# Kernel optimization log

Measured on AMD Instinct MI355X. Metric: run time of the kernel, lower is better.

The kernel has to match this reference:

```python
import jax, jax.numpy as jnp
from jax import lax

D_MODEL = 1024
BATCH = 8
SEQ = 8192
DEPTH = 2
DEC_BATCH = 32
DEC_SEQ = 16
PAST_LEN = 2048

CHUNK = 64
D_FF = 2816
EPS = 1e-6
F_MIN = 1e-30
POOL_WINDOWS = (2, 4, 8, 16)
POOL_GROUPS = 4
POOL_GROUP_DIM = 64
POOL_DIM = POOL_GROUPS * POOL_GROUP_DIM
POOL_HIST = max(POOL_WINDOWS) - 1
LRU_BLOCKS = 4
LRU_BLOCK_DIM = 64
LRU_DIM = LRU_BLOCKS * LRU_BLOCK_DIM
CONV_WIDTH = 4
LRU_C = 8.0
HG_HEADS = 4
HG_KDIM = 128
HG_VDIM = 128
HG_FDIM = HG_HEADS * HG_KDIM
HG_IDIM = HG_HEADS * HG_VDIM
MIX_DIM = POOL_DIM + LRU_DIM + HG_IDIM
IN_DIM = POOL_DIM + 2 * LRU_DIM + 2 * HG_FDIM + 2 * HG_IDIM
SPLITS = [POOL_DIM, POOL_DIM + LRU_DIM, POOL_DIM + 2 * LRU_DIM,
          POOL_DIM + 2 * LRU_DIM + HG_FDIM, POOL_DIM + 2 * LRU_DIM + 2 * HG_FDIM,
          POOL_DIM + 2 * LRU_DIM + 2 * HG_FDIM + HG_IDIM]


def rms_norm(x, g):
    xf = x.astype(jnp.float32)
    y = xf * lax.rsqrt(jnp.mean(xf * xf, axis=-1, keepdims=True) + EPS)
    return (y * g.astype(jnp.float32)).astype(x.dtype)


def swiglu(x, w_gate, w_up, w_down):
    return (jax.nn.silu(x @ w_gate) * (x @ w_up)) @ w_down


def pool_mixer(u, hist, pos0, w, scale):
    B, T, _ = u.shape
    up = jnp.concatenate([hist.astype(u.dtype), u], axis=1)
    cs = jnp.cumsum(up.astype(jnp.float32), axis=1)
    cs = jnp.concatenate([jnp.zeros((B, 1, POOL_DIM), jnp.float32), cs], axis=1)
    pos = pos0 + jnp.arange(T)
    end = cs[:, POOL_HIST + 1:]
    means = []
    for gi, win in enumerate(POOL_WINDOWS):
        sl = slice(gi * POOL_GROUP_DIM, (gi + 1) * POOL_GROUP_DIM)
        start = cs[:, POOL_HIST + 1 - win:POOL_HIST + 1 - win + T, sl]
        cnt = jnp.minimum(win, pos + 1).astype(jnp.float32)[None, :, None]
        means.append((end[..., sl] - start) / cnt)
    pooled = (jnp.concatenate(means, axis=-1) - u.astype(jnp.float32)).astype(u.dtype)
    pg = pooled.reshape(B, T, POOL_GROUPS, POOL_GROUP_DIM)
    y = jnp.einsum('btgc,gcd->btgd', pg, w).reshape(B, T, POOL_DIM) * scale
    return y, up[:, -POOL_HIST:]


def rglru_mixer(xb, gb, conv_hist, h0, pos0, conv_w, conv_b, w_a, b_a, w_x, b_x, lam):
    B, T, _ = xb.shape
    xp = jnp.concatenate([conv_hist.astype(xb.dtype), xb], axis=1)
    conv = jnp.broadcast_to(conv_b, (B, T, LRU_DIM)).astype(xb.dtype)
    for k in range(CONV_WIDTH):
        conv = conv + xp[:, k:k + T] * conv_w[k]
    xc = conv.reshape(B, T, LRU_BLOCKS, LRU_BLOCK_DIM)
    r = jax.nn.sigmoid(jnp.einsum('btgc,gcd->btgd', xc, w_a).reshape(B, T, LRU_DIM) + b_a)
    i = jax.nn.sigmoid(jnp.einsum('btgc,gcd->btgd', xc, w_x).reshape(B, T, LRU_DIM) + b_x)
    log_a = -LRU_C * jax.nn.softplus(-lam.astype(jnp.float32)) * r.astype(jnp.float32)
    a = jnp.exp(log_a)
    mult = jnp.sqrt(jnp.maximum(-jnp.expm1(2.0 * log_a), 0.0))
    pos = pos0 + jnp.arange(T)
    mult = jnp.where((pos == 0)[None, :, None], 1.0, mult)
    bterm = mult * (i * conv).astype(jnp.float32)
    bterm = bterm.at[:, 0].add(a[:, 0] * h0.astype(jnp.float32))

    def combine(left, right):
        a1, b1 = left
        a2, b2 = right
        return a1 * a2, a2 * b1 + b2

    _, h = lax.associative_scan(combine, (a, bterm), axis=1)
    y = (h * jax.nn.gelu(gb.astype(jnp.float32))).astype(xb.dtype)
    return y, xp[:, -(CONV_WIDTH - 1):], h[:, -1].astype(h0.dtype)


def hgrn2_mixer(q, fz, v, g, S0, lb, norm_g):
    B, T, _ = q.shape
    lb = lb.astype(jnp.float32)
    zf = fz.astype(jnp.float32)
    f = lb + (1.0 - lb) * jax.nn.sigmoid(zf)
    log_f = jnp.log(jnp.maximum(f, F_MIN))
    k = (1.0 - lb) * jax.nn.sigmoid(-zf)
    qf = jax.nn.silu(q.astype(jnp.float32))
    vf = v.astype(jnp.float32)
    n_chunks = -(-T // CHUNK)
    pad = n_chunks * CHUNK - T

    def to_chunks(t, dh):
        t = jnp.pad(t, ((0, 0), (0, pad), (0, 0)))
        return t.reshape(B, n_chunks, CHUNK, HG_HEADS, dh).transpose(1, 0, 3, 2, 4)

    qc, kc, fc = to_chunks(qf, HG_KDIM), to_chunks(k, HG_KDIM), to_chunks(log_f, HG_KDIM)
    vc = to_chunks(vf, HG_VDIM)
    causal = jnp.tril(jnp.ones((CHUNK, CHUNK), bool))[:, :, None]

    def step(S, inp):
        qb, kb, lfb, vb = inp
        b = jnp.cumsum(lfb, axis=-2)
        diff = b[..., :, None, :] - b[..., None, :, :]
        decay = jnp.where(causal, jnp.exp(jnp.where(causal, diff, 0.0)), 0.0)
        att = jnp.einsum('bhtk,bhsk,bhtsk->bhts', qb, kb, decay)
        o = jnp.einsum('bhts,bhsv->bhtv', att, vb) + jnp.einsum('bhtk,bhkv->bhtv', qb * jnp.exp(b), S)
        b_last = b[..., -1:, :]
        S_new = jnp.exp(b_last[..., 0, :])[..., None] * S + jnp.einsum(
            'bhsk,bhsv->bhkv', kb * jnp.exp(b_last - b), vb)
        return S_new, o

    S, o = lax.scan(step, S0.astype(jnp.float32), (qc, kc, fc, vc))
    o = o.transpose(1, 0, 3, 2, 4).reshape(B, n_chunks * CHUNK, HG_HEADS, HG_VDIM)[:, :T]
    o = o * lax.rsqrt(jnp.mean(o * o, axis=-1, keepdims=True) + EPS)
    o = o * norm_g.astype(jnp.float32).reshape(HG_HEADS, HG_VDIM)
    o = o.reshape(B, T, HG_IDIM) * jax.nn.silu(g.astype(jnp.float32))
    return o.astype(q.dtype), S.astype(S0.dtype)


def layer(x, pos0, pool_hist, conv_hist, h0, S0, lb, w):
    h = rms_norm(x, w['ffn1_norm'])
    x = x + 0.5 * swiglu(h, w['ffn1_w_gate'], w['ffn1_w_up'], w['ffn1_w_down'])
    h = rms_norm(x, w['mix_norm'])
    z = h @ w['w_in']
    u_a, xb, gb, q, fz, v, g = jnp.split(z, SPLITS, axis=-1)
    ya, new_pool = pool_mixer(u_a, pool_hist, pos0, w['pool_w'], w['pool_scale'])
    yb, new_conv, new_h = rglru_mixer(xb, gb, conv_hist, h0, pos0, w['conv_w'], w['conv_b'],
                                      w['lru_w_a'], w['lru_b_a'], w['lru_w_x'], w['lru_b_x'], w['lru_lambda'])
    yc, new_S = hgrn2_mixer(q, fz, v, g, S0, lb, w['hgrn_norm'])
    x = x + jnp.concatenate([ya, yb, yc], axis=-1) @ w['w_out']
    h = rms_norm(x, w['ffn2_norm'])
    x = x + 0.5 * swiglu(h, w['ffn2_w_gate'], w['ffn2_w_up'], w['ffn2_w_down'])
    return x, new_pool, new_conv, new_h, new_S


def setup_inputs(seed: int = 0) -> dict:
    key = jax.random.key(seed)
    ks = jax.random.split(key, 32)
    f32 = jnp.float32
    L = DEPTH

    def nrm(k, shape, scale):
        return scale * jax.random.normal(k, shape, f32)

    u = jax.random.uniform(ks[21], (L, LRU_DIM), f32, 0.9, 0.999)
    s = u ** (1.0 / LRU_C)
    lru_lambda = jnp.log(s) - jnp.log1p(-s)
    return {
        'x_prompt': nrm(ks[0], (BATCH, SEQ, D_MODEL), 1.0),
        'x_sample': nrm(ks[1], (DEC_BATCH, DEC_SEQ, D_MODEL), 1.0),
        'state_pool': nrm(ks[2], (L, DEC_BATCH, POOL_HIST, POOL_DIM), 1.0),
        'state_conv': nrm(ks[3], (L, DEC_BATCH, CONV_WIDTH - 1, LRU_DIM), 1.0),
        'state_lru': nrm(ks[4], (L, DEC_BATCH, LRU_DIM), 0.5),
        'state_hgrn': nrm(ks[5], (L, DEC_BATCH, HG_HEADS, HG_KDIM, HG_VDIM), 0.5),
        'ffn1_norm': 1.0 + nrm(ks[6], (L, D_MODEL), 0.02),
        'ffn1_w_gate': nrm(ks[7], (L, D_MODEL, D_FF), D_MODEL ** -0.5),
        'ffn1_w_up': nrm(ks[8], (L, D_MODEL, D_FF), D_MODEL ** -0.5),
        'ffn1_w_down': nrm(ks[9], (L, D_FF, D_MODEL), D_FF ** -0.5),
        'mix_norm': 1.0 + nrm(ks[10], (L, D_MODEL), 0.02),
        'w_in': nrm(ks[11], (L, D_MODEL, IN_DIM), D_MODEL ** -0.5),
        'pool_w': nrm(ks[12], (L, POOL_GROUPS, POOL_GROUP_DIM, POOL_GROUP_DIM), POOL_GROUP_DIM ** -0.5),
        'pool_scale': 1.0 + nrm(ks[13], (L, POOL_DIM), 0.02),
        'conv_w': nrm(ks[14], (L, CONV_WIDTH, LRU_DIM), CONV_WIDTH ** -0.5),
        'conv_b': nrm(ks[15], (L, LRU_DIM), 0.01),
        'lru_w_a': nrm(ks[16], (L, LRU_BLOCKS, LRU_BLOCK_DIM, LRU_BLOCK_DIM), LRU_BLOCK_DIM ** -0.5),
        'lru_b_a': nrm(ks[17], (L, LRU_DIM), 0.01),
        'lru_w_x': nrm(ks[18], (L, LRU_BLOCKS, LRU_BLOCK_DIM, LRU_BLOCK_DIM), LRU_BLOCK_DIM ** -0.5),
        'lru_b_x': nrm(ks[19], (L, LRU_DIM), 0.01),
        'lru_lambda': lru_lambda,
        'hgrn_lb_logits': nrm(ks[20], (L, HG_FDIM), 1.0),
        'hgrn_norm': 1.0 + nrm(ks[22], (L, HG_IDIM), 0.02),
        'w_out': nrm(ks[23], (L, MIX_DIM, D_MODEL), MIX_DIM ** -0.5),
        'ffn2_norm': 1.0 + nrm(ks[24], (L, D_MODEL), 0.02),
        'ffn2_w_gate': nrm(ks[25], (L, D_MODEL, D_FF), D_MODEL ** -0.5),
        'ffn2_w_up': nrm(ks[26], (L, D_MODEL, D_FF), D_MODEL ** -0.5),
        'ffn2_w_down': nrm(ks[27], (L, D_FF, D_MODEL), D_FF ** -0.5),
        'final_norm': 1.0 + nrm(ks[28], (D_MODEL,), 0.02),
    }


def reference(x_prompt, x_sample, state_pool, state_conv, state_lru, state_hgrn,
              ffn1_norm, ffn1_w_gate, ffn1_w_up, ffn1_w_down, mix_norm, w_in,
              pool_w, pool_scale, conv_w, conv_b, lru_w_a, lru_b_a, lru_w_x, lru_b_x, lru_lambda,
              hgrn_lb_logits, hgrn_norm, w_out, ffn2_norm, ffn2_w_gate, ffn2_w_up, ffn2_w_down,
              final_norm):
    lb_p = jax.nn.softmax(hgrn_lb_logits.astype(jnp.float32), axis=0)
    lower_bounds = jnp.maximum(jnp.cumsum(lb_p, axis=0) - lb_p[0], 0.0)

    def params(l):
        return {'ffn1_norm': ffn1_norm[l], 'ffn1_w_gate': ffn1_w_gate[l], 'ffn1_w_up': ffn1_w_up[l],
                'ffn1_w_down': ffn1_w_down[l], 'mix_norm': mix_norm[l], 'w_in': w_in[l],
                'pool_w': pool_w[l], 'pool_scale': pool_scale[l], 'conv_w': conv_w[l], 'conv_b': conv_b[l],
                'lru_w_a': lru_w_a[l], 'lru_b_a': lru_b_a[l], 'lru_w_x': lru_w_x[l], 'lru_b_x': lru_b_x[l],
                'lru_lambda': lru_lambda[l], 'hgrn_norm': hgrn_norm[l], 'w_out': w_out[l],
                'ffn2_norm': ffn2_norm[l], 'ffn2_w_gate': ffn2_w_gate[l], 'ffn2_w_up': ffn2_w_up[l],
                'ffn2_w_down': ffn2_w_down[l]}

    def run(x, pos0, pool, conv, lru, hg):
        pools, convs, lrus, hgs = [], [], [], []
        for l in range(DEPTH):
            x, sp, sc, sl, sh = layer(x, pos0, pool[l], conv[l], lru[l], hg[l], lower_bounds[l], params(l))
            pools.append(sp)
            convs.append(sc)
            lrus.append(sl)
            hgs.append(sh)
        return (rms_norm(x, final_norm), jnp.stack(pools), jnp.stack(convs),
                jnp.stack(lrus), jnp.stack(hgs))

    bp = x_prompt.shape[0]
    dt = x_prompt.dtype
    zero_pool = jnp.zeros((DEPTH, bp, POOL_HIST, POOL_DIM), dt)
# ... rest of the reference not shown
```

## Files before the change

kernel.hip:

```cpp
#include <hip/hip_runtime.h>
#include <hip/hip_cooperative_groups.h>
#include <cstdio>
#include <cstdint>
namespace cg = cooperative_groups;
namespace pg8 {
#define PG8_LAS __attribute__((address_space(3)))
typedef unsigned short bf16_t;
typedef short bf16x8 __attribute__((ext_vector_type(8)));
typedef float f32x4 __attribute__((ext_vector_type(4)));
typedef unsigned u32x4 __attribute__((ext_vector_type(4)));
constexpr int BM = 256, BK = 64, HALF = 128, HTB = HALF * BK * 2  , STAGE_BYTES = 8 * HTB, NXCD = 8, WGM = 8;

__host__ __device__ __forceinline__ int lds_byte(int r, int c) { const int st = (r >> 4) * 2 + (c >> 5), rr = r & 15, cc = c & 31, ob = rr * 64 + cc * 2; return st * 1024 + (ob ^ (((ob >> 9) & 1) << 5)); }
__host__ __device__ __forceinline__ void stage_rc(int b, int& R, int& C) { const int st = b / 1024, sb = b % 1024, swz = sb ^ (((sb >> 9) & 1) << 5); R = (st >> 1) * 16 + swz / 64; C = (st & 1) * 32 + (swz % 64) / 2; }
__host__ __device__ __forceinline__ int perm32(int rho) { const int n = rho >> 4, i = rho & 15; return 8 * (i >> 2) + 4 * n + (i & 3); }

constexpr int PART_NT = 4;
struct Unit { int pm, pn, kc; };
struct Gemm { const bf16_t* A; const bf16_t* Bt; int M, N, K; };

struct StaticOrder {
    int nM, nN, nwg, G, c;
    __host__ __device__ void init(int M, int N, int G_, int c_) { nM = M / BM; nN = N / BM; nwg = nM * nN; G = G_; c = c_; }
    __host__ __device__ void map(int L, int& pm, int& pn) const {
// ... 277 lines not shown
    DI void operator()(const f32x4 (&acc)[2][2][4][2], const pg8::Unit& u, int wr, int wc, int fr, int fq) const {
        if (u.kc >= 0) {
            float* pt = part + ((size_t)(((u.pm - MP / 256) * 4 + u.pn) * KSPLIT + u.kc)) * 65536 + (size_t)(wr * 64 + fr) * 256 + wc * 32 + 8 * fq;
#pragma unroll
            for (int ai = 0; ai < 2; ++ai)
#pragma unroll
                for (int m = 0; m < 4; ++m)
#pragma unroll
                    for (int bj = 0; bj < 2; ++bj) { float* q = pt + (size_t)(ai * 128 + m * 16) * 256 + bj * 128; *(f32x4*)q = acc[ai][bj][m][0]; *(f32x4*)(q + 4) = acc[ai][bj][m][1]; }
            return;
        }
        const int row0 = u.pm * 256 + wr * 64 + fr, col0 = u.pn * 256 + wc * 32 + 8 * fq;
#pragma unroll
        for (int ai = 0; ai < 2; ++ai) {
            u32x4 bb[4][2];
#pragma unroll
            for (int m = 0; m < 4; ++m)
#pragma unroll
                for (int bj = 0; bj < 2; ++bj) bb[m][bj] = *(const u32x4*)(XBin + (size_t)(row0 + ai * 128 + m * 16) * D + col0 + bj * 128);
#pragma unroll
            for (int m = 0; m < 4; ++m) {
                const int row = row0 + ai * 128 + m * 16;
                float sq = 0.f;
#pragma unroll
                for (int bj = 0; bj < 2; ++bj) {
                    const int col = col0 + bj * 128;
                    const u32x4 b = bb[m][bj];
                    f32x4 v0, v1;
                    v0[0] = __uint_as_float(b.x << 16) + alpha * acc[ai][bj][m][0][0]; v0[1] = __uint_as_float(b.x & 0xffff0000u) + alpha * acc[ai][bj][m][0][1];
                    v0[2] = __uint_as_float(b.y << 16) + alpha * acc[ai][bj][m][0][2]; v0[3] = __uint_as_float(b.y & 0xffff0000u) + alpha * acc[ai][bj][m][0][3];
                    v1[0] = __uint_as_float(b.z << 16) + alpha * acc[ai][bj][m][1][0]; v1[1] = __uint_as_float(b.z & 0xffff0000u) + alpha * acc[ai][bj][m][1][1];
                    v1[2] = __uint_as_float(b.w << 16) + alpha * acc[ai][bj][m][1][2]; v1[3] = __uint_as_float(b.w & 0xffff0000u) + alpha * acc[ai][bj][m][1][3];
                    u32x4 w; w.x = pk2(v0[0], v0[1]); w.y = pk2(v0[2], v0[3]); w.z = pk2(v1[0], v1[1]); w.w = pk2(v1[2], v1[3]);
                    *(u32x4*)(XB + (size_t)row * D + col) = w;
                    const float r0 = __uint_as_float(w.x << 16), r1 = __uint_as_float(w.x & 0xffff0000u), r2 = __uint_as_float(w.y << 16), r3 = __uint_as_float(w.y & 0xffff0000u),
                                r4 = __uint_as_float(w.z << 16), r5 = __uint_as_float(w.z & 0xffff0000u), r6 = __uint_as_float(w.w << 16), r7 = __uint_as_float(w.w & 0xffff0000u);
                    sq += (r0 * r0 + r1 * r1) + (r2 * r2 + r3 * r3) + (r4 * r4 + r5 * r5) + (r6 * r6 + r7 * r7);
                }
                sq += __shfl_xor(sq, 16); sq += __shfl_xor(sq, 32);
                if (fq == 0) ssq[(size_t)row * 16 + u.pn * 4 + wc] = sq;
            }
        }
    }
};

struct DownOrder {
    pg8::StaticOrder so;
    DI void init(int G, int c) { so.init(MP, D, G, c); }
    DI bool next(int i, pg8::Unit& u) const {
        const long L = (long)i * so.G + so.c;
        if (L >= so.nwg + 8 * KSPLIT) return false;
        const bool prompt = L < so.nwg;
        int pm, pn; so.map(prompt ? (int)L : 0, pm, pn);
        const int s = prompt ? 0 : (int)(L - so.nwg), t8 = s / KSPLIT;
        u.pm = prompt ? pm : MP / 256 + (t8 >> 2); u.pn = prompt ? pn : (t8 & 3); u.kc = prompt ? -1 : s - t8 * KSPLIT;
        return true;
    }
    DI void a_ready(const pg8::Unit&) const {}
    DI void done(const pg8::Unit&) const {}
};
DI void down_reduce(const Args& a) {
    int tid_ = threadIdx.x; asm volatile("" : "+v"(tid_));
    const int lane = tid_ & 63, gw = opaque_bid() * 8 + (tid_ >> 6), NGW = opaque_i(gridDim.x * 8);
    const float* part = (const float*)(a.ws + WS_US); bf16* XB = (bf16*)(a.ws + WS_XB); float* SSQ = (float*)(a.ws + WS_SSQ);
    for (int it = gw; it < MS * 4; it += NGW) {
        const int r = it >> 2, pn = it & 3;
        const float* pt = part + ((size_t)(((r >> 8) * 4 + pn) * KSPLIT)) * 65536 + (size_t)(r & 255) * 256 + lane * 4;
        f32x4 sm = (f32x4){0.f, 0.f, 0.f, 0.f};
#pragma unroll
        for (int kc = 0; kc < KSPLIT; ++kc) sm += *(const f32x4*)(pt + (size_t)kc * 65536);
        u32x2* xp = (u32x2*)(XB + (size_t)(MP + r) * D + pn * 256 + lane * 4); const u32x2 b = *xp;
        u32x2 o; o.x = pk2(__uint_as_float(b.x << 16) + 0.5f * sm[0], __uint_as_float(b.x & 0xffff0000u) + 0.5f * sm[1]); o.y = pk2(__uint_as_float(b.y << 16) + 0.5f * sm[2], __uint_as_float(b.y & 0xffff0000u) + 0.5f * sm[3]);
        *xp = o;
        const float r0 = __uint_as_float(o.x << 16), r1 = __uint_as_float(o.x & 0xffff0000u), r2 = __uint_as_float(o.y << 16), r3 = __uint_as_float(o.y & 0xffff0000u);
        const float sq = wave_sum((r0 * r0 + r1 * r1) + (r2 * r2 + r3 * r3));
        if (lane < 4) SSQ[(size_t)(MP + r) * 16 + pn * 4 + lane] = (lane == 0) ? sq : 0.f;
    }
}

DI void transpose_item(const float* W, int N, int Kdst, const float* gain, bf16* WT, int dst_row0, int kdst0, LAS float* scr, int k0, int n0, int lane) {
    {
        const int kr = lane >> 3, nc = (lane & 7) * 4; f32x4 w[8]; float g[8];
#pragma unroll
        for (int i = 0; i < 8; ++i) { const int kk = kr + 8 * i; w[i] = *(const f32x4*)(W + (size_t)(k0 + kk) * N + n0 + nc); g[i] = gain ? gain[k0 + kk] : 1.f; }
#pragma unroll
        for (int i = 0; i < 8; ++i) { const int kk = kr + 8 * i; LAS float* d = scr + kk * 33 + nc; d[0] = w[i][0] * g[i]; d[1] = w[i][1] * g[i]; d[2] = w[i][2] * g[i]; d[3] = w[i][3] * g[i]; }
    }
    LDS_WAIT(); asm volatile("" ::: "memory");
    const int c = lane & 7;
#pragma unroll
    for (int j = 0; j < 4; ++j) { const int n = (lane >> 3) + 8 * j; const LAS float* s = scr + (8 * c) * 33 + n;
        u32x4 o; o.x = pk2(s[0 * 33], s[1 * 33]); o.y = pk2(s[2 * 33], s[3 * 33]); o.z = pk2(s[4 * 33], s[5 * 33]); o.w = pk2(s[6 * 33], s[7 * 33]);
        *(u32x4*)(WT + (size_t)(dst_row0 + n) * Kdst + kdst0 + 8 * c) = o; }
    LDS_WAIT(); asm volatile("" ::: "memory");
}
constexpr int CV_GU = 16 * 88, CV_D = 44 * 32, CV_IN = 16 * 88, CV_OUT = 12 * 32, CV_ST = 2 * CV_GU + CV_D, CV_L = CV_IN + CV_OUT;
DI void conv_items(const Args& a, LAS unsigned char* lds, int lo, int hi, int gw, int NGW, int lane, int wave) {
    unsigned char* ws = a.ws; LAS float* scr = (LAS float*)(lds + wave * 16384);
    for (int it = lo + gw; it < hi; it += NGW) {
        int r = it;
        if (r < 4 * CV_ST) {
            const int st = r / CV_ST; r -= st * CV_ST; const int l = st >> 1, f2 = st & 1;
            const float* gain = a.in[f2 ? 24 : 6] + l * D;
            if (r < 2 * CV_GU) {
                const int up = r >= CV_GU; if (up) r -= CV_GU;
                const float* W = a.in[(f2 ? 25 : 7) + up] + (size_t)l * D * DFF;
                const int kb = r / 88, nb = r % 88, n0 = nb * 32;
                transpose_item(W, DFF, D, gain, (bf16*)(ws + WS_WGU + st * SZ_WGU), (n0 >> 7) * 256 + (n0 & 127) + up * 128, kb * 64, scr, kb * 64, n0, lane);
            } else {
                r -= 2 * CV_GU;
                const float* W = a.in[f2 ? 27 : 9] + (size_t)l * DFF * D;
                const int kb = r / 32, nb = r % 32;
                transpose_item(W, D, DFF, nullptr, (bf16*)(ws + WS_WD + st * SZ_WD), nb * 32, kb * 64, scr, kb * 64, nb * 32, lane);
            }
        } else {
            r -= 4 * CV_ST; const int l = r / CV_L; r -= l * CV_L;
            if (r < CV_IN) {
                const int kb = r / 88, nb = r % 88;
                transpose_item(a.in[11] + (size_t)l * D * INW, INW, D, a.in[10] + l * D, (bf16*)(ws + WS_WIN + l * SZ_WIN), nb * 32, kb * 64, scr, kb * 64, nb * 32, lane);
            } else {
                r -= CV_IN; const int kb = 4 + r / 32, nb = r % 32;
                transpose_item(a.in[23] + (size_t)l * D * D, D, D, nullptr, (bf16*)(ws + WS_WOUT + l * SZ_WOUT), nb * 32, kb * 64, scr, kb * 64, nb * 32, lane);
            }
        }
    }
}
DI void conv_fold(const Args& a, int l, int gt, int NGT) {
    for (int idx = gt; idx < 256 * 1024; idx += NGT) {
        const int n = idx & 1023, k = idx >> 10, g = k >> 6;
        const float* pw = a.in[12] + ((size_t)l * 256 + k) * 64; const float* sc = a.in[13] + l * 256 + g * 64; const float* wo = a.in[23] + (size_t)l * D * D + (size_t)(g * 64) * D + n;
        float s = 0.f;
#pragma unroll 8
        for (int d = 0; d < 64; ++d) s += pw[d] * sc[d] * wo[(size_t)d * D];
        ((bf16*)(a.ws + WS_WOUT + l * SZ_WOUT))[(size_t)n * D + k] = (bf16)f2bf(s);
    }
}
DI void tail_convert(const Args& a, LAS unsigned char* lds, int lo1, int hi1, int lo2, int hi2, int fold_l, int T, int G, int bid) {
    if (bid < T || hi1 <= lo1) return;
    int tid_ = threadIdx.x; asm volatile("" : "+v"(tid_));
    const int tid = tid_, lane = tid & 63, wave = tid >> 6, nb = G - T, b = bid - T;
    conv_items(a, lds, lo1, hi1, b * 8 + wave, nb * 8, lane, wave);
    if (hi2 > lo2) conv_items(a, lds, lo2, hi2, b * 8 + wave, nb * 8, lane, wave);
    if (fold_l >= 0) conv_fold(a, fold_l, b * NT + tid, nb * NT);
}
DI void p0_prologue(const Args& a, LAS unsigned char* lds) {
    int tid_ = threadIdx.x; asm volatile("" : "+v"(tid_));
    const int tid = tid_, lane = tid & 63, wave = tid >> 6;
    const int obid = opaque_bid(); const int gw = obid * 8 + wave, NGW = opaque_i(gridDim.x * 8);
    unsigned char* ws = a.ws;
    conv_items(a, lds, 0, 2 * CV_GU, gw, NGW, lane, wave);
    const int gt = obid * NT + tid, NGT = opaque_i(gridDim.x * NT);
    for (int idx = gt; idx < 2 * 2 * 4 * 4096; idx += NGT) {
        const int c = idx & 63, d = (idx >> 6) & 63, g = (idx >> 12) & 3, gate = (idx >> 14) & 1, l = idx >> 15;
        ((bf16*)(ws + WS_WG))[idx] = (bf16)f2bf(a.in[gate ? 18 : 16][((size_t)(l * 4 + g) * 64 + c) * 64 + d]);
    }
    for (int k = gt; k < 512; k += NGT) {
        const float l0 = a.in[21][k], l1 = a.in[21][512 + k], mx = fmaxf(l0, l1), e0 = fexp(l0 - mx), e1 = fexp(l1 - mx), p0 = e0 / (e0 + e1), p1 = e1 / (e0 + e1);
        float* LB = (float*)(ws + WS_LB); LB[k] = fmaxf(p0 - p0, 0.f); LB[512 + k] = fmaxf((p0 + p1) - p0, 0.f);
    }
    bf16* XB = (bf16*)(ws + WS_XB); float* SSQ = (float*)(ws + WS_SSQ);
    for (int m0 = gw; m0 < M; m0 += 4 * NGW) {
        f32x4 v[4][4];
#pragma unroll
        for (int q = 0; q < 4; ++q) { const int m = (m0 + q * NGW < M) ? m0 + q * NGW : m0;
            const float* xr = (m < MP) ? a.in[0] + (size_t)m * D : a.in[1] + (size_t)(m - MP) * D;
#pragma unroll
            for (int j = 0; j < 4; ++j) v[q][j] = ((const f32x4*)xr)[64 * j + lane]; }
#pragma unroll
        for (int q = 0; q < 4; ++q) { const int m = m0 + q * NGW;
            if (m < M) { float s = 0.f;
#pragma unroll
                for (int j = 0; j < 4; ++j) { u32x2 o; o.x = pk2(v[q][j].x, v[q][j].y); o.y = pk2(v[q][j].z, v[q][j].w); ((u32x2*)(XB + (size_t)m * D))[64 * j + lane] = o;
                    const float r0 = __uint_as_float(o.x << 16), r1 = __uint_as_float(o.x & 0xffff0000u), r2 = __uint_as_float(o.y << 16), r3 = __uint_as_float(o.y & 0xffff0000u);
                    s += (r0 * r0 + r1 * r1) + (r2 * r2 + r3 * r3); }
                s = wave_sum(s);
                if (lane < 16) SSQ[(size_t)m * 16 + lane] = (lane == 0) ? s : 0.f; } }
    }
}

constexpr int L_QT = 0, L_KT = 17408, L_QH = 34816, L_VT = 52224, L_ATT = 70656, L_SEG = 79872, L_RED = 83968;
constexpr int L_CONV = 0, L_XC = 65536, L_ZX = 65536 + 33792;
constexpr int L_ZP = 0;

struct HgPre { unsigned fz[8]; unsigned q[8]; u32x4 v0, v1; };
template <bool M3> DI void hg_load(HgPre& p, const Args& a, int ci, int h, int tid) {
    const Chunk ch = get_chunk(ci); const bf16* Z = (const bf16*)(a.ws + WS_HZ);
    const bf16* zp = Z + (size_t)(ch.row0 + 8 * (tid >> 6)) * INW + h * 128 + 2 * (tid & 63);
#pragma unroll
    for (int i = 0; i < 8; ++i) p.fz[i] = *(const unsigned*)(zp + ZC_F + i * INW);
    if (M3) {
#pragma unroll
        for (int i = 0; i < 8; ++i) p.q[i] = *(const unsigned*)(zp + ZC_Q + i * INW);
    }
    { const u32x4* pv = (const u32x4*)(Z + (size_t)(ch.row0 + (tid & 63)) * INW + ZC_V + h * 128 + (tid >> 6) * 16); p.v0 = pv[0]; p.v1 = pv[1]; }
}
#define HG_LOAD_F()                                                                                                   \
    const int kp = tid & 63, sg = tid >> 6;
#define HG_CUMSUM()                                                                                                   \
    const f32x2 lb2 = *(const f32x2*)(LB + l * 512 + h * 128 + 2 * kp); const float oml0 = 1.f - lb2[0], oml1 = 1.f - lb2[1];   \
    float bc0[8], bc1[8], kk0[8], kk1[8];                                                                             \
    { float run0 = 0.f, run1 = 0.f;                                                                                   \
      _Pragma("unroll") for (int i = 0; i < 8; ++i) { const bool ok = FULL || (8 * sg + i) < ch.nv;                  \
          const float s0 = sigm(__uint_as_float(p.fz[i] << 16)), s1 = sigm(__uint_as_float(p.fz[i] & 0xffff0000u));  \
          const float lf0 = __logf(fmaxf(lb2[0] + oml0 * s0, 1e-30f)), lf1 = __logf(fmaxf(lb2[1] + oml1 * s1, 1e-30f)); \
          run0 += ok ? lf0 : 0.f; run1 += ok ? lf1 : 0.f; bc0[i] = run0; bc1[i] = run1;                               \
          kk0[i] = ok ? oml0 * (1.f - s0) : 0.f; kk1[i] = ok ? oml1 * (1.f - s1) : 0.f; }                             \
      *(LAS f32x2*)(SEG + sg * 128 + 2 * kp) = (f32x2){run0, run1}; }                                                 \
    BAR_LDS();                                                                                                        \
    float boff0 = 0.f, boff1 = 0.f, bref0 = 0.f, bref1 = 0.f, blast0 = 0.f, blast1 = 0.f;                             \
    _Pragma("unroll") for (int s_ = 0; s_ < 8; ++s_) { const f32x2 sv = *(const LAS f32x2*)(SEG + s_ * 128 + 2 * kp); \
        if (s_ < sg) { boff0 += sv[0]; boff1 += sv[1]; } if (s_ < 4) { bref0 += sv[0]; bref1 += sv[1]; } blast0 += sv[0]; blast1 += sv[1]; }   \
    _Pragma("unroll") for (int i = 0; i < 8; ++i) { bc0[i] += boff0; bc1[i] += boff1; }

#define HG_STORE_VT()                                                                                                 \
    { const int s = tid & 63, vb = tid >> 6; const bool ok = FULL || s < ch.nv;                                       \
      const u32x4 w0 = ok ? p.v0 : (u32x4){0u, 0u, 0u, 0u}, w1 = ok ? p.v1 : (u32x4){0u, 0u, 0u, 0u};                 \
      LAS bf16* vt = VT + (vb * 16) * 72 + s;                                                                         \
      _Pragma("unroll") for (int i = 0; i < 4; ++i) { vt[(2 * i) * 72] = (bf16)(w0[i] & 0xffffu); vt[(2 * i + 1) * 72] = (bf16)(w0[i] >> 16);   \
          vt[(8 + 2 * i) * 72] = (bf16)(w1[i] & 0xffffu); vt[(8 + 2 * i + 1) * 72] = (bf16)(w1[i] >> 16); } }

template <bool FULL> DI void m1_lru_unit(const Args& a, LAS unsigned char* lds, int l, int ci) {
    int tid_ = threadIdx.x; asm volatile("" : "+v"(tid_));
    const int tid = tid_, lane = tid & 63, wave = tid >> 6;
    const Chunk ch = get_chunk(ci);
    const bf16* Z = (const bf16*)(a.ws + WS_HZ);
    LAS float* CONV = (LAS float*)(lds + L_CONV); LAS bf16* XC = (LAS bf16*)(lds + L_XC);
    {
        LAS bf16* ZX = (LAS bf16*)(lds + L_ZX);
        const bool hist_z = (!ch.smp && ch.cis > 0);
        {
            u32x4 v[5];
#pragma unroll
            for (int it = 0; it < 5; ++it) { const int idx = tid + it * NT, rr = idx >> 5, pc = idx & 31, tp = rr - 3;
                const bool use_z = (idx < ((FULL ? 64 : ch.nv) + 3) * 32) && (tp >= 0 || hist_z);
                v[it] = *(const u32x4*)(Z + (size_t)(ch.row0 + (use_z ? tp : 0)) * INW + ZC_XB + pc * 8);
                if (!use_z) v[it] = (u32x4){0u, 0u, 0u, 0u}; }
#pragma unroll
            for (int it = 0; it < 5; ++it) { const int idx = tid + it * NT, rr = idx >> 5, pc = idx & 31, tp = rr - 3;
                if (idx < ((FULL ? 64 : ch.nv) + 3) * 32) {
                    u32x4 x = v[it];
                    if (!FULL && ch.smp && tp < 0) { const f32x4* p = (const f32x4*)(a.in[3] + ((size_t)(l * 32 + ch.b) * 3 + (3 + tp)) * 256 + pc * 8); const f32x4 p0 = p[0], p1 = p[1];
                        x.x = pk2(p0[0], p0[1]); x.y = pk2(p0[2], p0[3]); x.z = pk2(p1[0], p1[1]); x.w = pk2(p1[2], p1[3]); }
                    *(LAS u32x4*)(ZX + rr * 256 + pc * 8) = x; } }
        }
        const int c4 = (tid & 63) * 4, tq = tid >> 6;
        const f32x4 w0 = *(const f32x4*)(a.in[14] + (l * 4 + 0) * 256 + c4), w1 = *(const f32x4*)(a.in[14] + (l * 4 + 1) * 256 + c4), w2 = *(const f32x4*)(a.in[14] + (l * 4 + 2) * 256 + c4),
                    w3 = *(const f32x4*)(a.in[14] + (l * 4 + 3) * 256 + c4), cb = *(const f32x4*)(a.in[15] + l * 256 + c4);
        BAR_LDS();
#pragma unroll
        for (int i = 0; i < 8; ++i) { const int t = tq + 8 * i;
// ... 238 lines not shown
            const float q0 = ok ? siluf(__uint_as_float(p.q[i] << 16)) : 0.f, q1 = ok ? siluf(__uint_as_float(p.q[i] & 0xffff0000u)) : 0.f;
            const float d0 = clampf(bc0[i] - bref0, -80.f, 80.f), d1 = clampf(bc1[i] - bref1, -80.f, 80.f);
            const float e0 = fexp(d0), e1 = fexp(d1), qe0 = q0 * e0, qe1 = q1 * e1;
            *(LAS unsigned*)(QT + t * 136 + 2 * kp) = pk2(qe0, qe1);
            *(LAS unsigned*)(KT + t * 136 + 2 * kp) = pk2(kk0[i] * frcp(e0), kk1[i] * frcp(e1));
            *(LAS unsigned*)(QH + t * 136 + 2 * kp) = pk2(qe0 * eb0, qe1 * eb1); }
    }
    HG_STORE_VT();
    BAR_LDS();
#pragma unroll
    for (int x = 0; x < 2; ++x) {
        const int idx = wave * 2 + x, tt = idx >> 2, st = idx & 3;
        f32x4 acc = (f32x4){0.f, 0.f, 0.f, 0.f};
        if (st <= tt) {
#pragma unroll
            for (int ks = 0; ks < 4; ++ks) { const bf16x8 af = *(const LAS bf16x8*)(KT + (st * 16 + l15) * 136 + ks * 32 + quad * 8); const bf16x8 bfr = *(const LAS bf16x8*)(QT + (tt * 16 + l15) * 136 + ks * 32 + quad * 8); acc = mfma16(af, bfr, acc); }
        }
        const int t = tt * 16 + l15, s0 = st * 16 + quad * 4;
        u32x2 o; o.x = pk2(s0 <= t ? acc[0] : 0.f, s0 + 1 <= t ? acc[1] : 0.f); o.y = pk2(s0 + 2 <= t ? acc[2] : 0.f, s0 + 3 <= t ? acc[3] : 0.f);
        *(LAS u32x2*)(ATT + t * 72 + s0) = o;
    }
    f32x4 oacc[4];
#pragma unroll
    for (int tt = 0; tt < 4; ++tt) oacc[tt] = (f32x4){0.f, 0.f, 0.f, 0.f};
    {
#pragma unroll
        for (int tt = 0; tt < 4; ++tt)
#pragma unroll
            for (int ks = 0; ks < 4; ++ks) { const bf16x8 bfr = *(const LAS bf16x8*)(QH + (tt * 16 + l15) * 136 + ks * 32 + quad * 8); oacc[tt] = mfma16(sf[ks], bfr, oacc[tt]); }
    }
    BAR_LDS();
    {
        bf16x8 vf[2];
#pragma unroll
        for (int ks = 0; ks < 2; ++ks) vf[ks] = *(const LAS bf16x8*)(VT + (wave * 16 + l15) * 72 + ks * 32 + quad * 8);
#pragma unroll
        for (int tt = 0; tt < 4; ++tt)
#pragma unroll
            for (int ks = 0; ks < 2; ++ks) { const bf16x8 bfr = *(const LAS bf16x8*)(ATT + (tt * 16 + l15) * 72 + ks * 32 + quad * 8); oacc[tt] = mfma16(vf[ks], bfr, oacc[tt]); }
    }
#pragma unroll
    for (int tt = 0; tt < 4; ++tt) { float s = (oacc[tt][0] * oacc[tt][0] + oacc[tt][1] * oacc[tt][1]) + (oacc[tt][2] * oacc[tt][2] + oacc[tt][3] * oacc[tt][3]);
        s += __shfl_xor(s, 16); s += __shfl_xor(s, 32); if (quad == 0) RED[wave * 64 + tt * 16 + l15] = s; }
    BAR_LDS();
    bf16* MIX = (bf16*)(a.ws + WS_MIX);
#pragma unroll
    for (int tt = 0; tt < 4; ++tt) { const int t = tt * 16 + l15;
        if (FULL || t < ch.nv) {
            float s = 0.f;
#pragma unroll
            for (int w = 0; w < 8; ++w) s += RED[w * 64 + t];
            const float rs = rsqrtf(s * (1.f / 128.f) + EPS);
            const size_t r = ch.row0 + t; const u32x2 gz = gzr[tt];
            const float g0 = siluf(__uint_as_float(gz.x << 16)), g1 = siluf(__uint_as_float(gz.x & 0xffff0000u)), g2 = siluf(__uint_as_float(gz.y << 16)), g3 = siluf(__uint_as_float(gz.y & 0xffff0000u));
            u32x2 o; o.x = pk2(oacc[tt][0] * rs * ng[0] * g0, oacc[tt][1] * rs * ng[1] * g1); o.y = pk2(oacc[tt][2] * rs * ng[2] * g2, oacc[tt][3] * rs * ng[3] * g3);
            *(u32x2*)(MIX + r * D + 512 + h * 128 + v0) = o;
        } }
    BAR_LDS();
}

DI void pf_final(const Args& a) {
    int tid_ = threadIdx.x; asm volatile("" : "+v"(tid_));
    const int lane = tid_ & 63, gw = opaque_bid() * 8 + (tid_ >> 6), NGW = opaque_i(gridDim.x * 8);
    const f32x4* fn = (const f32x4*)a.in[28]; const bf16* XB = (const bf16*)(a.ws + WS_XB); const float* SSQ = (const float*)(a.ws + WS_SSQ);
    f32x4 g[4];
#pragma unroll
    for (int j = 0; j < 4; ++j) g[j] = fn[64 * j + lane];
    for (int m0 = gw; m0 < M; m0 += 4 * NGW) {
        u32x2 x[4][4]; f32x4 p[4];
#pragma unroll
        for (int q = 0; q < 4; ++q) { const int m = (m0 + q * NGW < M) ? m0 + q * NGW : m0;
            p[q] = *(const f32x4*)(SSQ + (size_t)m * 16 + (lane & 3) * 4);
#pragma unroll
            for (int j = 0; j < 4; ++j) x[q][j] = ((const u32x2*)(XB + (size_t)m * D))[64 * j + lane]; }
#pragma unroll
        for (int q = 0; q < 4; ++q) { const int m = m0 + q * NGW;
            if (m < M) {
                float sq = (p[q][0] + p[q][1]) + (p[q][2] + p[q][3]); sq += __shfl_xor(sq, 1); sq += __shfl_xor(sq, 2);
                const float r = rsqrtf(sq * (1.f / 1024.f) + EPS);
                f32x4* yr = (f32x4*)(a.out + (size_t)m * D);
#pragma unroll
                for (int j = 0; j < 4; ++j) { f32x4 v;
                    v[0] = __uint_as_float(x[q][j].x << 16) * r * g[j][0]; v[1] = __uint_as_float(x[q][j].x & 0xffff0000u) * r * g[j][1]; v[2] = __uint_as_float(x[q][j].y << 16) * r * g[j][2]; v[3] = __uint_as_float(x[q][j].y & 0xffff0000u) * r * g[j][3];
                    yr[64 * j + lane] = v; } } }
    }
}

#define RLX_AGENT __ATOMIC_RELAXED, __HIP_MEMORY_SCOPE_AGENT
#define XB_TMO      128
#define XB_XCNT(j)  (256  + 64 * (j))
#define XB_XSUB(j)  (1280 + 64 * (j))
#define XB_XGEN(j)  (2304 + 64 * (j))
#define XB_TOP      3328
#define XB_TOPGEN   3392
#define XCD_BAR_WORDS 3456
#define XB_SPIN_CAP (1u << 18)

__device__ __forceinline__ unsigned xb_ld(unsigned* p)              { return __hip_atomic_load(p, __ATOMIC_RELAXED, __HIP_MEMORY_SCOPE_AGENT); }
__device__ __forceinline__ unsigned xb_add(unsigned* p, unsigned v) { return __hip_atomic_fetch_add(p, v, __ATOMIC_RELAXED, __HIP_MEMORY_SCOPE_AGENT); }
__device__ __forceinline__ unsigned xb_xcc_id() { return (unsigned)__builtin_amdgcn_s_getreg((3 << 11) | 20) & 0xFu; }
#define XB_SPIN(cond, bar) do { unsigned _sp = 0; while (cond) { __builtin_amdgcn_s_sleep(1); \
    if ((++_sp & 255u) == 0u) { if (xb_ld(&(bar)[XB_TMO])) break; if (_sp > XB_SPIN_CAP) { atomicAdd(&(bar)[XB_TMO], 1u); break; } } } } while (0)

struct XcdBarrier {
    unsigned* bar; unsigned x;
    volatile LAS unsigned* st;
};

__device__ __forceinline__ XcdBarrier xcd_barrier_post(unsigned* bar, volatile LAS unsigned* st) {
    XcdBarrier b; b.bar = bar; b.x = xb_xcc_id(); b.st = st;
    if (threadIdx.x == 0) (void)xb_add(&bar[XB_XCNT(b.x)], 1u);
    return b;
}
__device__ __forceinline__ void xcd_barrier_complete(unsigned* bar, unsigned x, unsigned& nloc, unsigned& nx) {
    const unsigned G = gridDim.x * gridDim.y * gridDim.z;
    unsigned sum, cnt, mine, sp = 0u;
    for (;;) {
        sum = 0u; cnt = 0u; mine = 0u;
#pragma unroll
        for (unsigned j = 0; j < 16; ++j) { const unsigned c = xb_ld(&bar[XB_XCNT(j)]); sum += c; cnt += (c > 0u) ? 1u : 0u; mine = (j == x) ? c : mine; }
        if (sum == G) break;
        __builtin_amdgcn_s_sleep(1);
        if ((++sp & 255u) == 0u) { if (xb_ld(&bar[XB_TMO])) break; if (sp > XB_SPIN_CAP) { atomicAdd(&bar[XB_TMO], 1u); break; } }
    }
    nloc = mine > 0u ? mine : 1u; nx = cnt > 0u ? cnt : 1u;
}

__device__ __forceinline__ void xcd_barrier(const XcdBarrier& b) {
    asm volatile("s_waitcnt vmcnt(0)" ::: "memory");
    __syncthreads();
    if (threadIdx.x == 0) {
        unsigned* bar = b.bar;
        __builtin_amdgcn_s_waitcnt(0);
        unsigned nloc = b.st[0], nx = b.st[1];
        if (nloc == 0u) { xcd_barrier_complete(bar, b.x, nloc, nx); b.st[0] = nloc; b.st[1] = nx; }
        const unsigned old = xb_add(&bar[XB_XSUB(b.x)], 1u);
        const unsigned gen = old / nloc;
        if (old + 1u == (gen + 1u) * nloc) {
            __builtin_amdgcn_fence(__ATOMIC_RELEASE, "agent");
            asm volatile("s_waitcnt vmcnt(0)" ::: "memory");
            const unsigned og = xb_add(&bar[XB_TOP], 1u);
            const unsigned tg = og / nx;
            if (og + 1u == (tg + 1u) * nx) xb_add(&bar[XB_TOPGEN], 1u);
            else XB_SPIN(xb_ld(&bar[XB_TOPGEN]) == tg, bar);
            __builtin_amdgcn_fence(__ATOMIC_ACQUIRE, "agent");
            xb_add(&bar[XB_XGEN(b.x)], 1u);
            asm volatile("s_waitcnt vmcnt(0)" ::: "memory");
        } else {
            XB_SPIN(xb_ld(&bar[XB_XGEN(b.x)]) == gen, bar);
            __builtin_amdgcn_fence(__ATOMIC_ACQUIRE, "agent");
            asm volatile("s_waitcnt vmcnt(0)" ::: "memory");
        }
    }
    __syncthreads();
}

__global__ void __launch_bounds__(NT, 2) fwd_kernel(Args a) {
    extern __shared__ __attribute__((aligned(16))) unsigned char lds_raw[];
    LAS unsigned char* lds = (LAS unsigned char*)lds_raw;
    cg::grid_group grid = cg::this_grid();
    unsigned char* ws = a.ws;
    const int G = gridDim.x, bid = blockIdx.x;
    int ph = 0;
    volatile LAS unsigned* bst = (volatile LAS unsigned*)(lds + LDS_BYTES - 64);
    unsigned* barw = (unsigned*)(ws + WS_BAR);
    XcdBarrier xbar; xbar.bar = barw; xbar.x = 0; xbar.st = bst;
#ifndef PHMASK
#define PHMASK 0xFFFFFFFFu
#endif
#ifndef REPMASK
#define REPMASK 0u
#endif
#define PH_BEGIN(id) if (((PHMASK >> (id)) & 1u) && ph >= a.ph_lo && ph < a.ph_hi) { constexpr int NREP = ((REPMASK >> (id)) & 1u) ? 2 : 1; for (int rep = 0; rep < NREP; ++rep) { const bool dummy = (rep + 1 < NREP); if (rep > 0) xcd_barrier(xbar);
#define PH_END   } if (ph + 1 < a.ph_hi) xcd_barrier(xbar); } ++ph;
    {
        if (ph >= a.ph_lo && ph < a.ph_hi) {
            if (bid == 0) for (int i = threadIdx.x; i < XCD_BAR_WORDS; i += NT) __hip_atomic_store(barw + i, 0u, RLX_AGENT);
            if (threadIdx.x < 2) bst[threadIdx.x] = 0u;
            for (int rep = 0; rep < (((REPMASK >> 0) & 1u) ? 2 : 1); ++rep) p0_prologue(a, lds);
            grid.sync();
            xbar = xcd_barrier_post(barw, bst);
        }
        ++ph;
    }
    bf16* XB = (bf16*)(ws + WS_XB); bf16* HZ = (bf16*)(ws + WS_HZ); bf16* MIX = (bf16*)(ws + WS_MIX); float* SSQ = (float*)(ws + WS_SSQ);
    for (int st = 0; st < 4; ++st) {
        const int l = st >> 1;
        PH_BEGIN(1) {
            pg8::Gemm g{XB, (const bf16*)(ws + WS_WGU + st * SZ_WGU), M, 2 * DFF, D}; pg8::StaticOrder S; S.init(M, 2 * DFF, G, bid);
            EpiSwiglu E{HZ, SSQ, lds};
            pg8::gemm_phase<EpiSwiglu, pg8::StaticOrder, true, true>(lds, g, S, E);
            if (st == 0) tail_convert(a, lds, 2 * CV_GU, CV_ST, 4 * CV_ST, 4 * CV_ST + CV_L, 0, S.nwg % G, G, bid);
            else if (st == 1) tail_convert(a, lds, 3 * CV_ST, 4 * CV_ST, 0, 0, -1, S.nwg % G, G, bid);
        } PH_END
        PH_BEGIN(2) {
            pg8::Gemm g{HZ, (const bf16*)(ws + WS_WD + st * SZ_WD), M, D, DFF}; DownOrder S; S.init(G, bid);
            EpiResid E{XB, dummy ? MIX : XB, dummy ? (float*)(ws + 963 * MiB) : SSQ, 0.5f, (float*)(ws + WS_US)};
            pg8::gemm_phase<EpiResid, DownOrder, true, true>(lds, g, S, E);
            if (st == 0) tail_convert(a, lds, CV_ST, 2 * CV_ST, 0, 0, -1, (S.so.nwg + 8 * KSPLIT) % G, G, bid);
        } PH_END
        PH_BEGIN(9) { down_reduce(a); } PH_END
        if ((st & 1) == 0) {
            PH_BEGIN(3) {
                pg8::Gemm g{XB, (const bf16*)(ws + WS_WIN + l * SZ_WIN), M, INW, D}; pg8::StaticOrder S; S.init(M, INW, G, bid);
                EpiScale E{HZ, SSQ, INW, lds};
                pg8::gemm_phase<EpiScale, pg8::StaticOrder, true, true>(lds, g, S, E);
                if (l == 0) tail_convert(a, lds, 2 * CV_ST, 3 * CV_ST, 0, 0, -1, S.nwg % G, G, bid);
            } PH_END
            PH_BEGIN(4) {
                for (int r2 = 0; r2 < (((REPMASK >> 9) & 1u) ? 2 : 1); ++r2) for (int u = bid; u < NCH; u += G) { if (u < NCH_P) m1_lru_unit<true>(a, lds, l, u); else m1_lru_unit<false>(a, lds, l, u); }
                for (int r2 = 0; r2 < (((REPMASK >> 10) & 1u) ? 2 : 1); ++r2) { int tid_ = threadIdx.x; asm volatile("" : "+v"(tid_)); const int tid = tid_;
                    int u = bid; while (u < NCH) u += G;     HgPre nx{}; if (u < NCH * 5) hg_load<false>(nx, a, (u - NCH) >> 2, (u - NCH) & 3, tid);
                    for (; u < NCH * 5; u += G) { const HgPre cur = nx; const int un = u + G; if (un < NCH * 5) hg_load<false>(nx, a, (un - NCH) >> 2, (un - NCH) & 3, tid);
                        if (((u - NCH) >> 2) < NCH_P) m1_hgrn_unit<true>(cur, a, lds, l, (u - NCH) >> 2, (u - NCH) & 3, tid); else m1_hgrn_unit<false>(cur, a, lds, l, (u - NCH) >> 2, (u - NCH) & 3, tid); } }
            } PH_END
            PH_BEGIN(5) { m2_scan(a, l); } PH_END
            PH_BEGIN(6) {
                for (int r2 = 0; r2 < (((REPMASK >> 11) & 1u) ? 2 : 1); ++r2) for (int u = bid; u < NCH; u += G) { if (u < NCH_P) m3_elem_unit<true>(a, lds, l, u); else m3_elem_unit<false>(a, lds, l, u); }
                for (int r2 = 0; r2 < (((REPMASK >> 12) & 1u) ? 2 : 1); ++r2) { int tid_ = threadIdx.x; asm volatile("" : "+v"(tid_)); const int tid = tid_;
                    int u = bid; while (u < NCH) u += G;     HgPre nx{}; if (u < NCH * 5) hg_load<true>(nx, a, (u - NCH) >> 2, (u - NCH) & 3, tid);
                    for (; u < NCH * 5; u += G) { const HgPre cur = nx; const int un = u + G; if (un < NCH * 5) hg_load<true>(nx, a, (un - NCH) >> 2, (un - NCH) & 3, tid);
                        if (((u - NCH) >> 2) < NCH_P) m3_hgrn_unit<true>(cur, a, lds, l, (u - NCH) >> 2, (u - NCH) & 3, tid); else m3_hgrn_unit<false>(cur, a, lds, l, (u - NCH) >> 2, (u - NCH) & 3, tid); } }
            } PH_END
            PH_BEGIN(7) {
                pg8::Gemm g{MIX, (const bf16*)(ws + WS_WOUT + l * SZ_WOUT), M, D, D}; pg8::StaticOrder S; S.init(M, D, G, bid);
                EpiResid E{XB, dummy ? HZ : XB, dummy ? (float*)(ws + 963 * MiB) : SSQ, 1.0f, nullptr};
                pg8::gemm_phase<EpiResid, pg8::StaticOrder, true, true>(lds, g, S, E);
                if (l == 0) tail_convert(a, lds, 4 * CV_ST + CV_L, 4 * CV_ST + 2 * CV_L, 0, 0, 1, S.nwg % G, G, bid);
            } PH_END
        }
    }
    PH_BEGIN(8) pf_final(a); PH_END
}

#ifndef MK_PER_PHASE
#define MK_PER_PHASE 0
#endif
constexpr int N_PHASES = 1 + 4 * 3 + 2 * 5 + 1;
extern "C" void kernel_launch(void* const* d_in, const int* in_sizes, int n_in, void* d_out, int out_size, void* d_ws, size_t ws_size, hipStream_t stream) {
    static int grid = 0;
    if (grid == 0) {
        if (n_in != 29 || (size_t)out_size != O_END || ws_size < WS_END + (REPMASK ? 8 * MiB : 0)) { fprintf(stderr, "kernel_launch: unexpected shapes: n_in %d out %d ws %zu (need %zu)\n", n_in, out_size, ws_size, (size_t)WS_END); grid = -1; return; }
        int dev = 0, cus = 0, per_cu = 0;
        if (hipGetDevice(&dev) != hipSuccess || hipDeviceGetAttribute(&cus, hipDeviceAttributeMultiprocessorCount, dev) != hipSuccess) { grid = -1; return; }
        if (hipFuncSetAttribute((const void*)fwd_kernel, hipFuncAttributeMaxDynamicSharedMemorySize, LDS_BYTES) != hipSuccess) { fprintf(stderr, "kernel_launch: hipFuncSetAttribute failed\n"); grid = -1; return; }
        if (hipOccupancyMaxActiveBlocksPerMultiprocessor(&per_cu, (const void*)fwd_kernel, NT, LDS_BYTES) != hipSuccess || per_cu < 1) { fprintf(stderr, "kernel_launch: occupancy query says %d\n", per_cu); per_cu = 1; }
        (void)hipGetLastError();
        grid = cus * per_cu;
    }
    if (grid < 0) return;
    Args a{};
    for (int i = 0; i < 29; ++i) a.in[i] = (const float*)d_in[i];
    a.out = (float*)d_out; a.ws = (unsigned char*)d_ws;
#if MK_PER_PHASE
    for (int p = 0; p < N_PHASES; ++p) { a.ph_lo = p; a.ph_hi = p + 1; void* args[] = {&a};
        hipError_t e = hipLaunchCooperativeKernel((const void*)fwd_kernel, dim3(grid), dim3(NT), args, LDS_BYTES, stream);
        if (e != hipSuccess) { fprintf(stderr, "launch %d failed: %s\n", p, hipGetErrorString(e)); break; } }
#else
    a.ph_lo = 0; a.ph_hi = N_PHASES; void* args[] = {&a};
    hipError_t e = hipLaunchCooperativeKernel((const void*)fwd_kernel, dim3(grid), dim3(NT), args, LDS_BYTES, stream);
    if (e != hipSuccess) fprintf(stderr, "cooperative launch failed: %s (grid %d)\n", hipGetErrorString(e), grid);
#endif
}
```

Measured before the change: 6.599 ms.

## Move all weight conversions into the prologue and use nontemporal loads/stores

```diff
diff --git a/kernel.hip b/kernel.hip
--- a/kernel.hip
+++ b/kernel.hip
@@ -383,7 +383,7 @@
     {
         const int kr = lane >> 3, nc = (lane & 7) * 4; f32x4 w[8]; float g[8];
 #pragma unroll
-        for (int i = 0; i < 8; ++i) { const int kk = kr + 8 * i; w[i] = *(const f32x4*)(W + (size_t)(k0 + kk) * N + n0 + nc); g[i] = gain ? gain[k0 + kk] : 1.f; }
+        for (int i = 0; i < 8; ++i) { const int kk = kr + 8 * i; w[i] = __builtin_nontemporal_load((const f32x4*)(W + (size_t)(k0 + kk) * N + n0 + nc)); g[i] = gain ? gain[k0 + kk] : 1.f; }
 #pragma unroll
         for (int i = 0; i < 8; ++i) { const int kk = kr + 8 * i; LAS float* d = scr + kk * 33 + nc; d[0] = w[i][0] * g[i]; d[1] = w[i][1] * g[i]; d[2] = w[i][2] * g[i]; d[3] = w[i][3] * g[i]; }
     }
@@ -395,62 +395,50 @@
         *(u32x4*)(WT + (size_t)(dst_row0 + n) * Kdst + kdst0 + 8 * c) = o; }
     LDS_WAIT(); asm volatile("" ::: "memory");
 }
-constexpr int CV_GU = 16 * 88, CV_D = 44 * 32, CV_IN = 16 * 88, CV_OUT = 12 * 32, CV_ST = 2 * CV_GU + CV_D, CV_L = CV_IN + CV_OUT;
-DI void conv_items(const Args& a, LAS unsigned char* lds, int lo, int hi, int gw, int NGW, int lane, int wave) {
-    unsigned char* ws = a.ws; LAS float* scr = (LAS float*)(lds + wave * 16384);
-    for (int it = lo + gw; it < hi; it += NGW) {
+DI void p0_prologue(const Args& a, LAS unsigned char* lds) {
+    int tid_ = threadIdx.x; asm volatile("" : "+v"(tid_));
+    const int tid = tid_, lane = tid & 63, wave = tid >> 6;
+    const int obid = opaque_bid(); const int gw = obid * 8 + wave, NGW = opaque_i(gridDim.x * 8);
+    unsigned char* ws = a.ws;
+    LAS float* scr = (LAS float*)(lds + wave * 16384);
+    constexpr int I_GU = 16 * 88, I_D = 44 * 32, I_IN = 16 * 88, I_OUT = 12 * 32;
+    constexpr int PER_ST = 2 * I_GU + I_D, PER_L = I_IN + I_OUT, NITEMS = 4 * PER_ST + 2 * PER_L;
+    for (int it = gw; it < NITEMS; it += NGW) {
         int r = it;
-        if (r < 4 * CV_ST) {
-            const int st = r / CV_ST; r -= st * CV_ST; const int l = st >> 1, f2 = st & 1;
+        if (r < 4 * PER_ST) {
+            const int st = r / PER_ST; r -= st * PER_ST; const int l = st >> 1, f2 = st & 1;
             const float* gain = a.in[f2 ? 24 : 6] + l * D;
-            if (r < 2 * CV_GU) {
-                const int up = r >= CV_GU; if (up) r -= CV_GU;
+            if (r < 2 * I_GU) {
+                const int up = r >= I_GU; if (up) r -= I_GU;
                 const float* W = a.in[(f2 ? 25 : 7) + up] + (size_t)l * D * DFF;
                 const int kb = r / 88, nb = r % 88, n0 = nb * 32;
                 transpose_item(W, DFF, D, gain, (bf16*)(ws + WS_WGU + st * SZ_WGU), (n0 >> 7) * 256 + (n0 & 127) + up * 128, kb * 64, scr, kb * 64, n0, lane);
             } else {
-                r -= 2 * CV_GU;
+                r -= 2 * I_GU;
                 const float* W = a.in[f2 ? 27 : 9] + (size_t)l * DFF * D;
                 const int kb = r / 32, nb = r % 32;
                 transpose_item(W, D, DFF, nullptr, (bf16*)(ws + WS_WD + st * SZ_WD), nb * 32, kb * 64, scr, kb * 64, nb * 32, lane);
             }
         } else {
-            r -= 4 * CV_ST; const int l = r / CV_L; r -= l * CV_L;
-            if (r < CV_IN) {
+            r -= 4 * PER_ST; const int l = r / PER_L; r -= l * PER_L;
+            if (r < I_IN) {
                 const int kb = r / 88, nb = r % 88;
                 transpose_item(a.in[11] + (size_t)l * D * INW, INW, D, a.in[10] + l * D, (bf16*)(ws + WS_WIN + l * SZ_WIN), nb * 32, kb * 64, scr, kb * 64, nb * 32, lane);
             } else {
-                r -= CV_IN; const int kb = 4 + r / 32, nb = r % 32;
+                r -= I_IN; const int kb = 4 + r / 32, nb = r % 32;
                 transpose_item(a.in[23] + (size_t)l * D * D, D, D, nullptr, (bf16*)(ws + WS_WOUT + l * SZ_WOUT), nb * 32, kb * 64, scr, kb * 64, nb * 32, lane);
             }
         }
     }
-}
-DI void conv_fold(const Args& a, int l, int gt, int NGT) {
-    for (int idx = gt; idx < 256 * 1024; idx += NGT) {
-        const int n = idx & 1023, k = idx >> 10, g = k >> 6;
+    const int gt = obid * NT + tid, NGT = opaque_i(gridDim.x * NT);
+    for (int idx = gt; idx < 2 * 256 * 1024; idx += NGT) {
+        const int n = idx & 1023, k = (idx >> 10) & 255, l = idx >> 18, g = k >> 6;
         const float* pw = a.in[12] + ((size_t)l * 256 + k) * 64; const float* sc = a.in[13] + l * 256 + g * 64; const float* wo = a.in[23] + (size_t)l * D * D + (size_t)(g * 64) * D + n;
         float s = 0.f;
 #pragma unroll 8
         for (int d = 0; d < 64; ++d) s += pw[d] * sc[d] * wo[(size_t)d * D];
-        ((bf16*)(a.ws + WS_WOUT + l * SZ_WOUT))[(size_t)n * D + k] = (bf16)f2bf(s);
-    }
-}
-DI void tail_convert(const Args& a, LAS unsigned char* lds, int lo1, int hi1, int lo2, int hi2, int fold_l, int T, int G, int bid) {
-    if (bid < T || hi1 <= lo1) return;
-    int tid_ = threadIdx.x; asm volatile("" : "+v"(tid_));
-    const int tid = tid_, lane = tid & 63, wave = tid >> 6, nb = G - T, b = bid - T;
-    conv_items(a, lds, lo1, hi1, b * 8 + wave, nb * 8, lane, wave);
-    if (hi2 > lo2) conv_items(a, lds, lo2, hi2, b * 8 + wave, nb * 8, lane, wave);
-    if (fold_l >= 0) conv_fold(a, fold_l, b * NT + tid, nb * NT);
-}
-DI void p0_prologue(const Args& a, LAS unsigned char* lds) {
-    int tid_ = threadIdx.x; asm volatile("" : "+v"(tid_));
-    const int tid = tid_, lane = tid & 63, wave = tid >> 6;
-    const int obid = opaque_bid(); const int gw = obid * 8 + wave, NGW = opaque_i(gridDim.x * 8);
-    unsigned char* ws = a.ws;
-    conv_items(a, lds, 0, 2 * CV_GU, gw, NGW, lane, wave);
-    const int gt = obid * NT + tid, NGT = opaque_i(gridDim.x * NT);
+        ((bf16*)(ws + WS_WOUT + l * SZ_WOUT))[(size_t)n * D + k] = (bf16)f2bf(s);
+    }
     for (int idx = gt; idx < 2 * 2 * 4 * 4096; idx += NGT) {
         const int c = idx & 63, d = (idx >> 6) & 63, g = (idx >> 12) & 3, gate = (idx >> 14) & 1, l = idx >> 15;
         ((bf16*)(ws + WS_WG))[idx] = (bf16)f2bf(a.in[gate ? 18 : 16][((size_t)(l * 4 + g) * 64 + c) * 64 + d]);
@@ -466,7 +454,7 @@
         for (int q = 0; q < 4; ++q) { const int m = (m0 + q * NGW < M) ? m0 + q * NGW : m0;
             const float* xr = (m < MP) ? a.in[0] + (size_t)m * D : a.in[1] + (size_t)(m - MP) * D;
 #pragma unroll
-            for (int j = 0; j < 4; ++j) v[q][j] = ((const f32x4*)xr)[64 * j + lane]; }
+            for (int j = 0; j < 4; ++j) v[q][j] = __builtin_nontemporal_load((const f32x4*)xr + 64 * j + lane); }
 #pragma unroll
         for (int q = 0; q < 4; ++q) { const int m = m0 + q * NGW;
             if (m < M) { float s = 0.f;
@@ -871,7 +859,7 @@
 #pragma unroll
                 for (int j = 0; j < 4; ++j) { f32x4 v;
                     v[0] = __uint_as_float(x[q][j].x << 16) * r * g[j][0]; v[1] = __uint_as_float(x[q][j].x & 0xffff0000u) * r * g[j][1]; v[2] = __uint_as_float(x[q][j].y << 16) * r * g[j][2]; v[3] = __uint_as_float(x[q][j].y & 0xffff0000u) * r * g[j][3];
-                    yr[64 * j + lane] = v; } } }
+                    __builtin_nontemporal_store(v, yr + 64 * j + lane); } } }
     }
 }
 
@@ -979,14 +967,11 @@
             pg8::Gemm g{XB, (const bf16*)(ws + WS_WGU + st * SZ_WGU), M, 2 * DFF, D}; pg8::StaticOrder S; S.init(M, 2 * DFF, G, bid);
             EpiSwiglu E{HZ, SSQ, lds};
             pg8::gemm_phase<EpiSwiglu, pg8::StaticOrder, true, true>(lds, g, S, E);
-            if (st == 0) tail_convert(a, lds, 2 * CV_GU, CV_ST, 4 * CV_ST, 4 * CV_ST + CV_L, 0, S.nwg % G, G, bid);
-            else if (st == 1) tail_convert(a, lds, 3 * CV_ST, 4 * CV_ST, 0, 0, -1, S.nwg % G, G, bid);
         } PH_END
         PH_BEGIN(2) {
             pg8::Gemm g{HZ, (const bf16*)(ws + WS_WD + st * SZ_WD), M, D, DFF}; DownOrder S; S.init(G, bid);
             EpiResid E{XB, dummy ? MIX : XB, dummy ? (float*)(ws + 963 * MiB) : SSQ, 0.5f, (float*)(ws + WS_US)};
             pg8::gemm_phase<EpiResid, DownOrder, true, true>(lds, g, S, E);
-            if (st == 0) tail_convert(a, lds, CV_ST, 2 * CV_ST, 0, 0, -1, (S.so.nwg + 8 * KSPLIT) % G, G, bid);
         } PH_END
         PH_BEGIN(9) { down_reduce(a); } PH_END
         if ((st & 1) == 0) {
@@ -994,7 +979,6 @@
                 pg8::Gemm g{XB, (const bf16*)(ws + WS_WIN + l * SZ_WIN), M, INW, D}; pg8::StaticOrder S; S.init(M, INW, G, bid);
                 EpiScale E{HZ, SSQ, INW, lds};
                 pg8::gemm_phase<EpiScale, pg8::StaticOrder, true, true>(lds, g, S, E);
-                if (l == 0) tail_convert(a, lds, 2 * CV_ST, 3 * CV_ST, 0, 0, -1, S.nwg % G, G, bid);
             } PH_END
             PH_BEGIN(4) {
                 for (int r2 = 0; r2 < (((REPMASK >> 9) & 1u) ? 2 : 1); ++r2) for (int u = bid; u < NCH; u += G) { if (u < NCH_P) m1_lru_unit<true>(a, lds, l, u); else m1_lru_unit<false>(a, lds, l, u); }
@@ -1015,7 +999,6 @@
                 pg8::Gemm g{MIX, (const bf16*)(ws + WS_WOUT + l * SZ_WOUT), M, D, D}; pg8::StaticOrder S; S.init(M, D, G, bid);
                 EpiResid E{XB, dummy ? HZ : XB, dummy ? (float*)(ws + 963 * MiB) : SSQ, 1.0f, nullptr};
                 pg8::gemm_phase<EpiResid, pg8::StaticOrder, true, true>(lds, g, S, E);
-                if (l == 0) tail_convert(a, lds, 4 * CV_ST + CV_L, 4 * CV_ST + 2 * CV_L, 0, 0, 1, S.nwg % G, G, bid);
             } PH_END
         }
     }
```

After: 6.526 ms (median of 3 runs). No clear change (-1.1%).
